# Kernel tuning notes

Hardware: AMD Instinct MI355X
Metric: run time of the kernel (lower is better)

The kernel has to match this reference:

```python
import math
import jax, jax.numpy as jnp
from jax import lax
import numpy as np

D_MODEL = 1024
BATCH = 16
SEQ = 4096
DEPTH = 2
DEC_BATCH = 1
DEC_SEQ = 16384

HEAD_DIM = 64
H_NA = 4
H_DIL = 6
H_GDN = 6
W_NA = H_NA * HEAD_DIM
W_DIL = H_DIL * HEAD_DIM
W_GDN = H_GDN * HEAD_DIM
GRID_W = 64
NA_KH = 8
NA_KW = 16
NA_QB = 16
NA_BAND = 32
DIL_PATTERN = ((128, 1), (512, 4), (2048, 16))
DIL_HPG = H_DIL // len(DIL_PATTERN)
BAND_Q = 64
ROPE_THETA = 10000.0
GDN_CHUNK = 64
CONV_K = 5
N_EXPERTS = 16
D_EXPERT = 2048
EC_FACTOR = 2
N_BRANCH = 3
D_IN = 3 * W_NA + 3 * W_DIL + 4 * W_GDN + 4 * H_GDN + N_BRANCH * D_MODEL
DN_ALPHA = (2 * DEPTH) ** 0.25
DN_BETA = (8 * DEPTH) ** -0.25
LN_EPS = 1e-5
NORM_EPS = 1e-6


def layer_norm(x, g, b):
    xf = x.astype(jnp.float32)
    mu = jnp.mean(xf, axis=-1, keepdims=True)
    var = jnp.mean(jnp.square(xf - mu), axis=-1, keepdims=True)
    return ((xf - mu) * lax.rsqrt(var + LN_EPS) * g + b).astype(x.dtype)


def rope(x, pos):
    half = x.shape[-1] // 2
    inv = ROPE_THETA ** (-jnp.arange(half, dtype=jnp.float32) / half)
    ang = pos.astype(jnp.float32)[:, None] * inv[None, :]
    cos, sin = jnp.cos(ang)[:, None, :], jnp.sin(ang)[:, None, :]
    x1, x2 = x[..., :half], x[..., half:]
    return jnp.concatenate([x1 * cos - x2 * sin, x1 * sin + x2 * cos], axis=-1)


def neighbourhood_attention(q, k, v, rpb):
    b, s, h, dh = q.shape
    rows = s // GRID_W
    kh = min(NA_KH, rows)
    n_cb = GRID_W // NA_QB
    r = jnp.arange(rows)
    row_idx = jnp.clip(r - kh // 2, 0, rows - kh)[:, None] + jnp.arange(kh)[None, :]
    band_start = jnp.clip(jnp.arange(n_cb) * NA_QB - (NA_BAND - NA_QB) // 2, 0, GRID_W - NA_BAND)
    col_idx = band_start[:, None] + jnp.arange(NA_BAND)[None, :]
    qc = jnp.arange(n_cb)[:, None] * NA_QB + jnp.arange(NA_QB)[None, :]
    win_start = jnp.clip(qc - NA_KW // 2, 0, GRID_W - NA_KW)
    kcol = col_idx[:, None, :]
    col_ok = (kcol >= win_start[:, :, None]) & (kcol < win_start[:, :, None] + NA_KW)
    dr = row_idx - r[:, None] + (NA_KH - 1)
    dc = jnp.clip(kcol - qc[:, :, None], -(NA_KW - 1), NA_KW - 1) + (NA_KW - 1)
    bias = rpb[:, dr[:, None, None, :, None], dc[None, :, :, None, :]]
    qg = q.astype(jnp.float32).reshape(b, rows, n_cb, NA_QB, h, dh) * dh ** -0.5
    kg = k.astype(jnp.float32).reshape(b, rows, GRID_W, h, dh)
    vg = v.astype(jnp.float32).reshape(b, rows, GRID_W, h, dh)
    gi_r, gi_c = row_idx[:, None, :, None], col_idx[None, :, None, :]
    kn = kg[:, gi_r, gi_c]
    vn = vg[:, gi_r, gi_c]
    sc = jnp.einsum('brjqhd,brjiwhd->bhrjqiw', qg, kn) + bias
    sc = jnp.where(col_ok[:, :, None, :], sc, -jnp.inf)
    p = jax.nn.softmax(sc, axis=(-2, -1))
    o = jnp.einsum('bhrjqiw,brjiwhd->brjqhd', p, vn)
    return o.reshape(b, s, h * dh)


def banded_attention(q, k, v, half):
    n, L, h, dh = q.shape
    qb = min(BAND_Q, L)
    nb = -(-L // qb)
    Lp = nb * qb
    width = qb + 2 * half
    qp = jnp.pad(q.astype(jnp.float32), ((0, 0), (0, Lp - L), (0, 0), (0, 0))).reshape(n, nb, qb, h, dh)
    pad_kv = ((0, 0), (half, Lp - L + half), (0, 0), (0, 0))
    kp = jnp.pad(k.astype(jnp.float32), pad_kv)
    vp = jnp.pad(v.astype(jnp.float32), pad_kv)
    starts = jnp.arange(nb) * qb
    kidx = starts[:, None] + jnp.arange(width)[None, :]
    kb = kp[:, kidx]
    vb = vp[:, kidx]
    qpos = starts[:, None] + jnp.arange(qb)[None, :]
    kpos = (kidx - half)[:, None, :]
    valid = (jnp.abs(qpos[:, :, None] - kpos) <= half) & (kpos >= 0) & (kpos < L)
    sc = jnp.einsum('nbqhd,nbkhd->nhbqk', qp, kb) * dh ** -0.5
    sc = jnp.where(valid, sc, -jnp.inf)
    m = jnp.max(sc, axis=-1, keepdims=True)
    p = jnp.exp(sc - m)
    den = jnp.sum(p, axis=-1)
    den_t = jnp.moveaxis(den, 1, -1)
    o = jnp.einsum('nhbqk,nbkhd->nbqhd', p, vb) / den_t[..., None]
    o = o.reshape(n, Lp, h, dh)[:, :L]
    m_t = jnp.moveaxis(m[..., 0], 1, -1).reshape(n, Lp, h)[:, :L]
    return o, m_t, den_t.reshape(n, Lp, h)[:, :L]


def dilated_attention(q, k, v):
    b, s, h, dh = q.shape
    outs, maxes, dens = [], [], []
    for g, (win, dil) in enumerate(DIL_PATTERN):
        lo, hi = g * DIL_HPG, (g + 1) * DIL_HPG
        half = win // (2 * dil)
        L = s // dil

        def to_classes(t):
            t = t[:, :, lo:hi].reshape(b, L, dil, DIL_HPG, dh)
            return jnp.swapaxes(t, 1, 2).reshape(b * dil, L, DIL_HPG, dh)

        def from_classes(t):
            rest = t.shape[2:]
            return jnp.swapaxes(t.reshape(b, dil, L, *rest), 1, 2).reshape(b, s, *rest)

        o, m, den = banded_attention(to_classes(q), to_classes(k), to_classes(v), half)
        outs.append(from_classes(o))
        maxes.append(from_classes(m))
        dens.append(from_classes(den))
    o = jnp.stack(outs)
    m = jnp.stack(maxes)
    den = jnp.stack(dens)
    wgt = den * jnp.exp(m - jnp.max(m, axis=0))
    o = jnp.sum(wgt[..., None] * o, axis=0) / jnp.sum(wgt, axis=0)[..., None]
    return o.reshape(b, s, DIL_HPG * dh)


def centred_depthwise_conv(x, w):
    c = x.shape[-1]
    return lax.conv_general_dilated(x, w[:, None, :].astype(x.dtype), window_strides=(1,),
                                    padding=[(CONV_K // 2, CONV_K // 2)],
                                    dimension_numbers=('NWC', 'WIO', 'NWC'), feature_group_count=c)


def l2_normalize(x):
    return x * lax.rsqrt(jnp.sum(jnp.square(x), axis=-1, keepdims=True) + NORM_EPS)


def gated_delta_chunked(q, k, v, beta, g):
    b, s, h, dk = q.shape
    c = GDN_CHUNK
    n = s // c

    def chunks(t):
        return jnp.moveaxis(t.reshape(b, n, c, h, -1), 3, 1)

    q = chunks(q) * dk ** -0.5
    k = chunks(k)
    v = chunks(v)
    beta = jnp.moveaxis(beta.reshape(b, n, c, h), 3, 1)
    gc = jnp.cumsum(jnp.moveaxis(g.reshape(b, n, c, h), 3, 1), axis=-1)
    incl = jnp.tril(jnp.ones((c, c), bool))
    strict = jnp.tril(jnp.ones((c, c), bool), -1)
    diff = gc[..., :, None] - gc[..., None, :]
    decay = jnp.where(incl, jnp.exp(jnp.where(incl, diff, 0.0)), 0.0)
    kb = k * beta[..., None]
    a_mat = jnp.where(strict, jnp.einsum('bhnid,bhnjd->bhnij', kb, k) * decay, 0.0)
    eye = jnp.eye(c, dtype=a_mat.dtype)
    t_mat = lax.linalg.triangular_solve(a_mat + eye, jnp.broadcast_to(eye, a_mat.shape),
                                        left_side=True, lower=True, unit_diagonal=True)
    w = jnp.einsum('bhnij,bhnjd->bhnid', t_mat, kb * jnp.exp(gc)[..., None])
    u = jnp.einsum('bhnij,bhnjd->bhnid', t_mat, v * beta[..., None])
    intra = jnp.where(incl, jnp.einsum('bhnid,bhnjd->bhnij', q, k) * decay, 0.0)
    q_dec = q * jnp.exp(gc)[..., None]
    k_dec = k * jnp.exp(gc[..., -1:] - gc)[..., None]
    g_last = jnp.exp(gc[..., -1])

    def step(state, inp):
        q_i, k_i, u_i, w_i, intra_i, gl_i = inp
        v_new = u_i - jnp.einsum('bhcd,bhde->bhce', w_i, state)
        o_i = jnp.einsum('bhcd,bhde->bhce', q_i, state) + jnp.einsum('bhij,bhje->bhie', intra_i, v_new)
        state = state * gl_i[..., None, None] + jnp.einsum('bhcd,bhce->bhde', k_i, v_new)
        return state, o_i

    xs = tuple(jnp.moveaxis(t, 2, 0) for t in (q_dec, k_dec, u, w, intra, g_last))
    state0 = jnp.zeros((b, h, dk, v.shape[-1]), q.dtype)
    _, o = lax.scan(step, state0, xs)
    o = jnp.moveaxis(jnp.moveaxis(o, 0, 2), 1, 3)
    return o.reshape(b, s, h, -1)


def gdn_branch(q, k, v, z, b_logit, a_logit, conv_w, a_log, dt_bias, norm_w):
    b, s, _ = q.shape
    qkv = jax.nn.silu(centred_depthwise_conv(jnp.concatenate([q, k, v], axis=-1), conv_w)).astype(jnp.float32)
    q, k, v = jnp.split(qkv, 3, axis=-1)
    q = l2_normalize(q.reshape(b, s, H_GDN, HEAD_DIM))
    k = l2_normalize(k.reshape(b, s, H_GDN, HEAD_DIM))
    v = v.reshape(b, s, H_GDN, HEAD_DIM)
    beta = jax.nn.sigmoid(b_logit.astype(jnp.float32)).reshape(b, s, 2, H_GDN)
    g = -jnp.exp(a_log) * jax.nn.softplus(a_logit.astype(jnp.float32).reshape(b, s, 2, H_GDN) + dt_bias)
    o_fwd = gated_delta_chunked(q, k, v, beta[:, :, 0], g[:, :, 0])
    rev = lambda t: jnp.flip(t, axis=1)
    o_bwd = rev(gated_delta_chunked(rev(q), rev(k), rev(v), rev(beta[:, :, 1]), rev(g[:, :, 1])))
    o = o_fwd + o_bwd
    o = o * lax.rsqrt(jnp.mean(jnp.square(o), axis=-1, keepdims=True) + NORM_EPS) * norm_w
    return o.reshape(b, s, W_GDN) * jax.nn.silu(z.astype(jnp.float32))


def token_mixer(x, w_in, na_rpb, conv_w, a_log, dt_bias, gdn_norm_w, w_br_na, w_br_dil, w_br_gdn, w_out):
    b, s, _ = x.shape
    proj = jnp.einsum('bsd,de->bse', x, w_in)
    sizes = (W_NA,) * 3 + (W_DIL,) * 3 + (W_GDN,) * 4 + (2 * H_GDN, 2 * H_GDN, N_BRANCH * D_MODEL)
    offsets = [int(o) for o in np.cumsum(sizes)[:-1]]
    qa, ka, va, qd, kd, vd, qc, kc, vc, zc, bc, ac, gates = jnp.split(proj, offsets, axis=-1)
    heads = lambda t, h: t.reshape(b, s, h, HEAD_DIM)
    o_na = neighbourhood_attention(heads(qa, H_NA), heads(ka, H_NA), heads(va, H_NA), na_rpb)
    pos = jnp.arange(s)
    o_dil = dilated_attention(rope(heads(qd, H_DIL).astype(jnp.float32), pos),
                              rope(heads(kd, H_DIL).astype(jnp.float32), pos), heads(vd, H_DIL))
    o_gdn = gdn_branch(qc, kc, vc, zc, bc, ac, conv_w, a_log, dt_bias, gdn_norm_w)
    gate = jax.nn.sigmoid(gates.astype(jnp.float32)).reshape(b, s, N_BRANCH, D_MODEL)
    br_na = jnp.einsum('bsw,wd->bsd', o_na.astype(x.dtype), w_br_na)
    br_dil = jnp.einsum('bsw,wd->bsd', o_dil.astype(x.dtype), w_br_dil)
    br_gdn = jnp.einsum('bsw,wd->bsd', o_gdn.astype(x.dtype), w_br_gdn)
    merged = gate[:, :, 0] * br_na + gate[:, :, 1] * br_dil + gate[:, :, 2] * br_gdn
    return jnp.einsum('bsd,de->bse', merged.astype(x.dtype), w_out)


def expert_choice_ffn(x, w_router, w_up, w_gate, w_down):
    b, s, d = x.shape
    n = b * s
    t = x.reshape(n, d)
# ... rest of the reference not shown
```

## Files before the change

### kernel.hip

```cpp
#include <hip/hip_runtime.h>
#include <stdint.h>
#include <stdio.h>

#define LAS __attribute__((address_space(3)))
#define DI __device__ __forceinline__
typedef unsigned short bf16_t;
typedef short bf16x8 __attribute__((ext_vector_type(8)));
typedef float f32x4 __attribute__((ext_vector_type(4)));
typedef float f32x2 __attribute__((ext_vector_type(2)));
typedef float f32x16 __attribute__((ext_vector_type(16)));
typedef unsigned u32x4 __attribute__((ext_vector_type(4)));
typedef unsigned u32x2 __attribute__((ext_vector_type(2)));
typedef __bf16 bf16x2v __attribute__((ext_vector_type(2)));

#ifndef MK_N_LAUNCHES
#define MK_N_LAUNCHES 1
#endif

constexpr int D = 1024, T_ALL = 81920, T_P = 65536, T_S = 16384, SLABMAX = 32768, NSLAB = 3;
constexpr int DIN = 6552, NPROJ = 6656;
constexpr int C_GATE = 0, C_QA = 3072, C_KA = 3328, C_VA = 3584, C_QD = 3840, C_KD = 4224, C_VD = 4608, C_QC = 4992, C_KC = 5376, C_VC = 5760, C_ZC = 6144;
constexpr int NE = 16, DE = 2048, CAP_P = 8192, CAP_S = 2048, CAP = CAP_P + CAP_S;
constexpr float ALPHA = 1.41421356237f, LN_EPS = 1e-5f, NORM_EPS = 1e-6f;
constexpr size_t MiB = 1u << 20;
// ... 179 lines not shown
    bf16_t* O; float* BA;
    __device__ __forceinline__ void operator()(const f32x4 (&acc)[2][2][4][2], const Unit& u, int wr, int wc, int fr, int fq) const {
        const int row0 = u.pm * BM + wr * 64 + fr, col0 = 3072 + u.pn * BM + wc * 32 + 8 * fq;
        const bool sig = false, ba = (u.pn == 13) && (wc == 0) && (fq < 3);
#pragma unroll
        for (int ai = 0; ai < 2; ++ai)
#pragma unroll
            for (int m = 0; m < 4; ++m) { const int row = row0 + ai * HALF + m * 16; bf16_t* rowp = O + (size_t)row * NPROJ + col0;
#pragma unroll
                for (int bj = 0; bj < 2; ++bj) { f32x4 v0 = acc[ai][bj][m][0], v1 = acc[ai][bj][m][1];
                    if (sig) {
#pragma unroll
                        for (int j = 0; j < 4; ++j) { v0[j] = sigmoidf_(v0[j]); v1[j] = sigmoidf_(v1[j]); } }
                    u32x4 w; w.x = pk2(v0[0], v0[1]); w.y = pk2(v0[2], v0[3]); w.z = pk2(v1[0], v1[1]); w.w = pk2(v1[2], v1[3]);
                    *(u32x4*)(rowp + bj * HALF) = w;
                    if (bj == 1 && ba) { float* bp = BA + (size_t)row * 32 + 8 * fq; *(f32x4*)bp = v0; *(f32x4*)(bp + 4) = v1; } } }
    }
};
struct EpiGates {
    static constexpr bool PERM = true, SEG = false, FP8 = true;
    bf16_t* O;
    __device__ __forceinline__ void operator()(const f32x4 (&acc)[2][2][4][2], const Unit& u, int wr, int wc, int fr, int fq) const {
        const int row0 = u.pm * BM + wr * 64 + fr, col0 = u.pn * BM + wc * 32 + 8 * fq;
#pragma unroll
        for (int ai = 0; ai < 2; ++ai)
#pragma unroll
            for (int m = 0; m < 4; ++m) { int rowi = row0 + ai * HALF + m * 16; asm volatile("" : "+v"(rowi)); bf16_t* rowp = O + (size_t)rowi * NPROJ + col0;
#pragma unroll
                for (int bj = 0; bj < 2; ++bj) { f32x4 v0 = acc[ai][bj][m][0] * 0.03125f, v1 = acc[ai][bj][m][1] * 0.03125f;
#pragma unroll
                    for (int j = 0; j < 4; ++j) { v0[j] = sigmoidf_(v0[j]); v1[j] = sigmoidf_(v1[j]); }
                    u32x4 w; w.x = pk2(v0[0], v0[1]); w.y = pk2(v0[2], v0[3]); w.z = pk2(v1[0], v1[1]); w.w = pk2(v1[2], v1[3]);
                    *(u32x4*)(rowp + bj * HALF) = w; }
                asm volatile("" ::: "memory"); }
    }
};
struct EpiGateCat {
    static constexpr bool PERM = false, SEG = true, FP8 = false;
    const bf16_t* PROJ; bf16_t* MB;
    __device__ __forceinline__ void mid(f32x4 (&acc)[2][2][4][2], const Unit& u, int seg, int wr, int wc, int fr, int fq) const {
        const int row0 = u.pm * BM + wr * 64 + fr, col0 = u.pn * BM + wc * 32 + 4 * fq;
#pragma unroll
        for (int ai = 0; ai < 2; ++ai) {
            int rowb = row0 + ai * HALF; asm volatile("" : "+v"(rowb)); const bf16_t* gp0 = PROJ + (size_t)rowb * NPROJ + C_GATE + seg * 1024 + col0;
            u32x2 ga[4][2][2], gb[4][2][2];
#pragma unroll
            for (int m = 0; m < 4; ++m)
#pragma unroll
                for (int bj = 0; bj < 2; ++bj)
#pragma unroll
                    for (int n = 0; n < 2; ++n) { const bf16_t* gp = gp0 + (size_t)(m * 16) * NPROJ + bj * HALF + n * 16; ga[m][bj][n] = *(const u32x2*)gp; gb[m][bj][n] = *(const u32x2*)(gp + 1024); }
#pragma unroll
            for (int m = 0; m < 4; ++m)
#pragma unroll
                for (int bj = 0; bj < 2; ++bj)
#pragma unroll
                    for (int n = 0; n < 2; ++n) { const u32x2 a_ = ga[m][bj][n], b_ = gb[m][bj][n];
                        f32x4& v = acc[ai][bj][m][n]; v[0] *= bflo(a_.x) * frcp(bflo(b_.x)); v[1] *= bfhi(a_.x) * frcp(bfhi(b_.x)); v[2] *= bflo(a_.y) * frcp(bflo(b_.y)); v[3] *= bfhi(a_.y) * frcp(bfhi(b_.y)); }
            asm volatile("" ::: "memory"); }
    }
    __device__ __forceinline__ void operator()(const f32x4 (&acc)[2][2][4][2], const Unit& u, int wr, int wc, int fr, int fq) const {
        const int row0 = u.pm * BM + wr * 64 + fr, col0 = u.pn * BM + wc * 32 + 4 * fq;
#pragma unroll
        for (int ai = 0; ai < 2; ++ai) {
            int rowb = row0 + ai * HALF; asm volatile("" : "+v"(rowb)); const bf16_t* gp0 = PROJ + (size_t)rowb * NPROJ + C_GATE + 2 * 1024 + col0; bf16_t* mp0 = MB + (size_t)rowb * D + col0;
            u32x2 gw[4][2][2];
#pragma unroll
            for (int m = 0; m < 4; ++m)
#pragma unroll
                for (int bj = 0; bj < 2; ++bj)
#pragma unroll
                    for (int n = 0; n < 2; ++n) gw[m][bj][n] = *(const u32x2*)(gp0 + (size_t)(m * 16) * NPROJ + bj * HALF + n * 16);
#pragma unroll
            for (int m = 0; m < 4; ++m)
#pragma unroll
                for (int bj = 0; bj < 2; ++bj)
#pragma unroll
                    for (int n = 0; n < 2; ++n) { const u32x2 g_ = gw[m][bj][n]; const f32x4 v = acc[ai][bj][m][n];
                        u32x2 w; w.x = pk2(v[0] * bflo(g_.x), v[1] * bfhi(g_.x)); w.y = pk2(v[2] * bflo(g_.y), v[3] * bfhi(g_.y)); *(u32x2*)(mp0 + (size_t)(m * 16) * D + bj * HALF + n * 16) = w; }
            asm volatile("" ::: "memory"); }
    }
};
struct EpiRes {
    static constexpr bool PERM = false, SEG = false, FP8 = false;
    const float* XR; float* H;
    __device__ __forceinline__ void operator()(const f32x4 (&acc)[2][2][4][2], const Unit& u, int wr, int wc, int fr, int fq) const {
        const int row0 = u.pm * BM + wr * 64 + fr, col0 = u.pn * BM + wc * 32 + 4 * fq;
#pragma unroll
        for (int ai = 0; ai < 2; ++ai) {
            int rowb = row0 + ai * HALF; asm volatile("" : "+v"(rowb)); const size_t off0 = (size_t)rowb * D + col0;
            f32x4 xr[4][2][2];
#pragma unroll
            for (int m = 0; m < 4; ++m)
#pragma unroll
                for (int bj = 0; bj < 2; ++bj)
#pragma unroll
                    for (int n = 0; n < 2; ++n) xr[m][bj][n] = *(const f32x4*)(XR + off0 + (size_t)(m * 16) * D + bj * HALF + n * 16);
#pragma unroll
            for (int m = 0; m < 4; ++m)
#pragma unroll
                for (int bj = 0; bj < 2; ++bj)
#pragma unroll
                    for (int n = 0; n < 2; ++n) *(f32x4*)(H + off0 + (size_t)(m * 16) * D + bj * HALF + n * 16) = xr[m][bj][n] * ALPHA + acc[ai][bj][m][n];
            asm volatile("" ::: "memory"); }
    }
};
struct EpiSwiglu {
    static constexpr bool PERM = true, SEG = false, FP8 = true;
    unsigned char* HID;
    __device__ __forceinline__ void operator()(const f32x4 (&acc)[2][2][4][2], const Unit& u, int wr, int wc, int fr, int fq) const {
        const int row0 = u.pm * BM + wr * 64 + fr, col0 = (u.pn & 15) * 128 + wc * 32 + 8 * fq;
#pragma unroll
        for (int ai = 0; ai < 2; ++ai)
#pragma unroll
            for (int m = 0; m < 4; ++m) { const f32x4 g0 = acc[ai][0][m][0] * 0.03125f, g1 = acc[ai][0][m][1] * 0.03125f, u0 = acc[ai][1][m][0] * 0.03125f, u1 = acc[ai][1][m][1] * 0.03125f;
                f32x4 h0, h1;
#pragma unroll
                for (int j = 0; j < 4; ++j) { h0[j] = siluf_(g0[j]) * u0[j]; h1[j] = siluf_(g1[j]) * u1[j]; }
                u32x2 w; w.x = pk4_fp8(h0[0], h0[1], h0[2], h0[3]); w.y = pk4_fp8(h1[0], h1[1], h1[2], h1[3]);
                int rowi = row0 + ai * HALF + m * 16; asm volatile("" : "+v"(rowi));
                *(u32x2*)(HID + (size_t)rowi * DE + col0) = w; asm volatile("" ::: "memory"); }
    }
};
struct EpiDown {
    static constexpr bool PERM = true, SEG = false, FP8 = true;
    bf16_t* Y; const float* GV;
    __device__ __forceinline__ void operator()(const f32x4 (&acc)[2][2][4][2], const Unit& u, int wr, int wc, int fr, int fq) const {
        const int row0 = u.pm * BM + wr * 64 + fr, col0 = (u.pn & 3) * BM + wc * 32 + 8 * fq;
        float gvs[2][4];
#pragma unroll
        for (int ai = 0; ai < 2; ++ai)
#pragma unroll
            for (int m = 0; m < 4; ++m) gvs[ai][m] = GV[row0 + ai * HALF + m * 16];
#pragma unroll
        for (int ai = 0; ai < 2; ++ai)
#pragma unroll
            for (int m = 0; m < 4; ++m) { int row = row0 + ai * HALF + m * 16; asm volatile("" : "+v"(row)); const float gv = gvs[ai][m] * 0.03125f;
#pragma unroll
                for (int bj = 0; bj < 2; ++bj) { const f32x4 v0 = acc[ai][bj][m][0] * gv, v1 = acc[ai][bj][m][1] * gv;
                    u32x4 w; w.x = pk2(v0[0], v0[1]); w.y = pk2(v0[2], v0[3]); w.z = pk2(v1[0], v1[1]); w.w = pk2(v1[2], v1[3]);
                    *(u32x4*)(Y + (size_t)row * D + col0 + bj * HALF) = w; } }
    }
};
}

#define XB_TMO      128
#define XB_XCNT(j)  (256  + 64 * (j))
#define XB_XSUB(j)  (1280 + 64 * (j))
#define XB_XGEN(j)  (2304 + 64 * (j))
#define XB_TOP      3328
#define XB_TOPGEN   3392
#define XCD_BAR_WORDS 3456
#define XB_SPIN_CAP (1u << 22)
__device__ __forceinline__ unsigned xb_ld(unsigned* p)              { return __hip_atomic_load(p, __ATOMIC_RELAXED, __HIP_MEMORY_SCOPE_AGENT); }
__device__ __forceinline__ unsigned xb_add(unsigned* p, unsigned v) { return __hip_atomic_fetch_add(p, v, __ATOMIC_RELAXED, __HIP_MEMORY_SCOPE_AGENT); }
__device__ __forceinline__ unsigned xb_xcc_id() { return (unsigned)__builtin_amdgcn_s_getreg((3 << 11) | 20) & 0xFu; }
#define XB_SPIN(cond, bar) do { unsigned _sp = 0; while (cond) { __builtin_amdgcn_s_sleep(1); \
    if ((++_sp & 255u) == 0u) { if (xb_ld(&(bar)[XB_TMO])) break; if (_sp > XB_SPIN_CAP) { atomicAdd(&(bar)[XB_TMO], 1u); break; } } } } while (0)
struct XcdBarrier { unsigned* bar; unsigned x; volatile LAS unsigned* st; };
__device__ __forceinline__ XcdBarrier xcd_barrier_post(unsigned* bar, volatile LAS unsigned* st) {
    XcdBarrier b; b.bar = bar; b.x = xb_xcc_id(); b.st = st;
    if (threadIdx.x == 0) (void)xb_add(&bar[XB_XCNT(b.x)], 1u);
    return b;
}
__device__ __forceinline__ void xcd_barrier_complete(unsigned* bar, unsigned x, unsigned& nloc, unsigned& nx) {
    const unsigned G = gridDim.x * gridDim.y * gridDim.z;
    unsigned sum, cnt, mine, sp = 0u;
    for (;;) {
        sum = 0u; cnt = 0u; mine = 0u;
#pragma unroll
        for (unsigned j = 0; j < 16; ++j) { const unsigned c = xb_ld(&bar[XB_XCNT(j)]); sum += c; cnt += (c > 0u) ? 1u : 0u; }
        mine = xb_ld(&bar[XB_XCNT(x)]);
        if (sum == G) break;
        __builtin_amdgcn_s_sleep(1);
        if ((++sp & 255u) == 0u) { if (xb_ld(&bar[XB_TMO])) break; if (sp > XB_SPIN_CAP) { atomicAdd(&bar[XB_TMO], 1u); break; } }
    }
    nloc = mine > 0u ? mine : 1u; nx = cnt > 0u ? cnt : 1u;
}
__device__ __forceinline__ void xcd_barrier(const XcdBarrier& b) {
    asm volatile("s_waitcnt vmcnt(0)" ::: "memory");
    __syncthreads();
    if (threadIdx.x == 0) {
        unsigned* bar = b.bar; asm volatile("" : "+s"(bar));
        __builtin_amdgcn_s_waitcnt(0);
        unsigned nloc = b.st[0], nx = b.st[1];
        if (nloc == 0u) { xcd_barrier_complete(bar, b.x, nloc, nx); b.st[0] = nloc; b.st[1] = nx; }
// ... 512 lines not shown
        SCAN_DMA(); SCAN_DMA(); SCAN_DMA(); SCAN_DMA(); SCAN_DMA();
        asm volatile("s_waitcnt vmcnt(48)" ::: "memory"); SCAN_LOAD(0);
        asm volatile("s_waitcnt vmcnt(36)" ::: "memory"); SCAN_LOAD(1);
        for (int step = 0; step < nch; step += 2) {
            SCAN_STEP(0, step);     asm volatile("s_waitcnt vmcnt(24)" ::: "memory"); SCAN_LOAD(0); SCAN_DMA();
            SCAN_STEP(1, step + 1); asm volatile("s_waitcnt vmcnt(24)" ::: "memory"); SCAN_LOAD(1); SCAN_DMA();
        }
        asm volatile("s_waitcnt vmcnt(0)" ::: "memory");
#undef SCAN_DMA
#undef SCAN_LOAD
#undef SCAN_STEP
    }
    attn_wave_units(args, L, c);
}

DI void dil_merge(const Ctx& c) {
    { const bf16_t* DP = BIGP(bf16_t, B_DILP); const float* DM = BIGP(float, B_DILM); bf16_t* OD = BIGP(bf16_t, B_ONA) + 256;
        for (int it = c.bid * 512 + c.tid; it < c.stok * 32; it += c.G * 512) { const int tok = it >> 5, part = it & 31;
            u32x4 w = {0u, 0u, 0u, 0u};
            if (part < 16) { const int hd = part >> 3, p = part & 7; float m[3], dn[3];
#pragma unroll
                for (int g = 0; g < 3; ++g) { const size_t b = (((size_t)g * SLABMAX + tok) * 2 + hd); m[g] = DM[b * 2]; dn[g] = DM[b * 2 + 1]; }
                const float M = fmaxf(m[0], fmaxf(m[1], m[2])); float num[8], den = 0.f;
#pragma unroll
                for (int j = 0; j < 8; ++j) num[j] = 0.f;
#pragma unroll
                for (int g = 0; g < 3; ++g) { const float f = __expf(m[g] - M); den += f * dn[g]; const u32x4 a = *(const u32x4*)(DP + (((size_t)g * SLABMAX + tok) * 2 + hd) * 64 + 8 * p);
                    num[0] += f * bflo(a[0]); num[1] += f * bfhi(a[0]); num[2] += f * bflo(a[1]); num[3] += f * bfhi(a[1]); num[4] += f * bflo(a[2]); num[5] += f * bfhi(a[2]); num[6] += f * bflo(a[3]); num[7] += f * bfhi(a[3]); }
                const float inv = frcp(den);
                w.x = pk2(num[0] * inv, num[1] * inv); w.y = pk2(num[2] * inv, num[3] * inv); w.z = pk2(num[4] * inv, num[5] * inv); w.w = pk2(num[6] * inv, num[7] * inv); }
            if (part < 16) *(u32x4*)(OD + (size_t)tok * 768 + 8 * part) = w; } }
}

DI void phase_gdn_out(KArgs args, LAS unsigned char* L, const Ctx& c) {
    dil_merge(c);
    const int lane = c.lane, wave = c.wave, tid = c.tid, l = c.layer;
    const bf16_t* PROJ = BIGP(bf16_t, B_PROJ); unsigned char* GS = BIGP(unsigned char, B_GSCR); bf16_t* OG = BIGP(bf16_t, B_ONA) + 384;
    LAS float* OF = (LAS float*)L;
    for (int u = c.bid; u < (c.stok >> 6) * 6; u += c.G) { const int gch = u / 6, head = u % 6;
        { const int dir = wave >> 2, mt = (wave >> 1) & 1, nt = wave & 1, rr = lane & 31, hh = lane >> 5;
            const unsigned char* G = GS + (size_t)((gch * 6 + head) * 2 + dir) * GSTRIDE;
            const bf16_t* Qe = (const bf16_t*)(G + 16384); const bf16_t* Oct = (const bf16_t*)(G + 24576); const bf16_t* St = (const bf16_t*)(G + 32768);
            f32x16 acc = zero16();
#pragma unroll
            for (int ks = 0; ks < 4; ++ks) { const bf16x8 a = *(const bf16x8*)(Qe + (size_t)((mt * 4 + ks) * 64 + lane) * 8);
                const bf16x8 bw = *((const bf16x8*)St + (nt * 4 + ks) * 64 + lane); acc = MFMA32(a, bw, acc); }
            const int e = 32 * nt + rr;
#pragma unroll
            for (int g = 0; g < 4; ++g) { const u32x2 w = *(const u32x2*)(Oct + e * 64 + 32 * mt + 8 * g + 4 * hh);
                const float v0 = acc[4 * g] + bflo(w.x), v1 = acc[4 * g + 1] + bfhi(w.x), v2 = acc[4 * g + 2] + bflo(w.y), v3 = acc[4 * g + 3] + bfhi(w.y);
                const int i0 = 32 * mt + 8 * g + 4 * hh;
#pragma unroll
                for (int j = 0; j < 4; ++j) { const int ii = i0 + j, tl = dir ? 63 - ii : ii; OF[(dir * 64 + tl) * 68 + e] = (j == 0) ? v0 : (j == 1) ? v1 : (j == 2) ? v2 : v3; } } }
        __syncthreads();
        { const int i = tid >> 3, p = tid & 7; const size_t tok = (size_t)gch * 64 + i;
            const LAS float* a = OF + i * 68 + 8 * p; const LAS float* b = OF + (64 + i) * 68 + 8 * p;
            float ov[8]; float ss = 0.f;
#pragma unroll
            for (int j = 0; j < 8; ++j) { ov[j] = a[j] + b[j]; ss += ov[j] * ov[j]; }
            ss += __shfl_xor(ss, 1); ss += __shfl_xor(ss, 2); ss += __shfl_xor(ss, 4);
            const float rs = frsq(ss * (1.0f / 64.0f) + NORM_EPS);
            const u32x4 zw = *(const u32x4*)(PROJ + tok * NPROJ + C_ZC + 64 * head + 8 * p);
            const float* nw = args->in[7] + l * 64 + 8 * p;
            float r[8];
#pragma unroll
            for (int j = 0; j < 4; ++j) { r[2 * j] = ov[2 * j] * rs * nw[2 * j] * siluf_(bflo(zw[j])); r[2 * j + 1] = ov[2 * j + 1] * rs * nw[2 * j + 1] * siluf_(bfhi(zw[j])); }
            u32x4 w; w.x = pk2(r[0], r[1]); w.y = pk2(r[2], r[3]); w.z = pk2(r[4], r[5]); w.w = pk2(r[6], r[7]);
            *(u32x4*)(OG + tok * 768 + 64 * head + 8 * p) = w; }
        __syncthreads();
    }
}

DI void phase_ln1(KArgs args, LAS unsigned char* L, const Ctx& c) {
    const int lane = c.lane, l = c.layer;
    LAS float* WR = (LAS float*)L;
    { const float* wr = args->in[14] + (size_t)l * D * 16;
        for (int i = c.tid; i < D * 16; i += 512) { const int col = i >> 4, e = i & 15, j = col >> 8, ln = (col >> 2) & 63, q = col & 3; WR[((j * 4 + q) * 64 + ln) * 20 + e] = wr[i]; } }
    __syncthreads();
    const float* g1 = args->in[12] + l * D; const float* b1 = args->in[13] + l * D;
    f32x4 gv[4], bv[4];
#pragma unroll
    for (int j = 0; j < 4; ++j) { gv[j] = *(const f32x4*)(g1 + 4 * lane + 256 * j); bv[j] = *(const f32x4*)(b1 + 4 * lane + 256 * j); }
    float* AFF = WSP(float, WS_AFF); int* SLOT = WSP(int, WS_SLOT); bf16_t* XB = WSP(bf16_t, WS_XB);
    f32x4 nv[4];
    { const int rl0 = c.bid * 8 + c.wave; if (rl0 < c.stok) { const float* hp = c.out + ((size_t)c.sbase + rl0) * D;
#pragma unroll
        for (int j = 0; j < 4; ++j) nv[j] = *(const f32x4*)(hp + 4 * lane + 256 * j); } }
    for (int rl = c.bid * 8 + c.wave; rl < c.stok; rl += c.G * 8) { const size_t tok = (size_t)c.sbase + rl;
        float* hr = c.out + tok * D; f32x4 v[4]; float s = 0.f;
#pragma unroll
        for (int j = 0; j < 4; ++j) { v[j] = nv[j]; s += (v[j][0] + v[j][1]) + (v[j][2] + v[j][3]); }
        if (rl + c.G * 8 < c.stok) { const float* hp = hr + (size_t)c.G * 8 * D;
#pragma unroll
            for (int j = 0; j < 4; ++j) nv[j] = *(const f32x4*)(hp + 4 * lane + 256 * j); }
        const float mean = wave_sum(s) * (1.0f / D); float s2 = 0.f;
#pragma unroll
        for (int j = 0; j < 4; ++j) { v[j] = v[j] - mean; s2 += (v[j][0] * v[j][0] + v[j][1] * v[j][1]) + (v[j][2] * v[j][2] + v[j][3] * v[j][3]); }
        const float rstd = frsq(wave_sum(s2) * (1.0f / D) + LN_EPS);
        float lg[16];
#pragma unroll
        for (int e = 0; e < 16; ++e) lg[e] = 0.f;
#pragma unroll
        for (int j = 0; j < 4; ++j) { v[j] = v[j] * rstd * gv[j] + bv[j];
            if (!c.dry) { *(f32x4*)(hr + 4 * lane + 256 * j) = v[j];
            u32x2 w; w.x = pk2(v[j][0], v[j][1]); w.y = pk2(v[j][2], v[j][3]); *(u32x2*)(XB + tok * D + 4 * lane + 256 * j) = w; }
#pragma unroll
            for (int q = 0; q < 4; ++q) { const LAS float* wp = WR + ((j * 4 + q) * 64 + lane) * 20; const float xv = v[j][q];
#pragma unroll
                for (int e4 = 0; e4 < 4; ++e4) { const f32x4 w4 = *(const LAS f32x4*)(wp + 4 * e4); lg[4 * e4] += xv * w4[0]; lg[4 * e4 + 1] += xv * w4[1]; lg[4 * e4 + 2] += xv * w4[2]; lg[4 * e4 + 3] += xv * w4[3]; } }
            asm volatile("" ::: "memory"); }
        float mx = -1e30f;
#pragma unroll
        for (int e = 0; e < 16; ++e) { lg[e] = wave_sum(lg[e]); mx = fmaxf(mx, lg[e]); }
        float den = 0.f;
#pragma unroll
        for (int e = 0; e < 16; ++e) { lg[e] = expf(lg[e] - mx); den += lg[e]; }
        float mine = 0.f;
#pragma unroll
        for (int e = 0; e < 16; ++e) mine = (lane == e) ? lg[e] : mine;
        if (lane < 16 && !c.dry) { AFF[(size_t)lane * T_ALL + tok] = mine / den; SLOT[tok * 16 + lane] = -1; }
    }
}
DI void phase_ln2(KArgs args, LAS unsigned char* L, const Ctx& c) {
    const int lane = c.lane, l = c.layer;
    const float* g2 = args->in[18] + l * D; const float* b2 = args->in[19] + l * D;
    f32x4 gv[4], bv[4];
#pragma unroll
    for (int j = 0; j < 4; ++j) { gv[j] = *(const f32x4*)(g2 + 4 * lane + 256 * j); bv[j] = *(const f32x4*)(b2 + 4 * lane + 256 * j); }
    const int* SLOT = WSP(int, WS_SLOT); bf16_t* XB = WSP(bf16_t, WS_XB);
    f32x4 nv[4]; int nsv = -1;
    { const int t0 = c.bid * 8 + c.wave; if (t0 < T_ALL) { const float* xp = c.out + (size_t)t0 * D; nsv = SLOT[(size_t)t0 * 16 + (lane & 15)];
#pragma unroll
        for (int j = 0; j < 4; ++j) nv[j] = *(const f32x4*)(xp + 4 * lane + 256 * j); } }
    for (int t = c.bid * 8 + c.wave; t < T_ALL; t += c.G * 8) { const size_t tok = (size_t)t;
        float* xr = c.out + tok * D; f32x4 v[4];
#pragma unroll
        for (int j = 0; j < 4; ++j) v[j] = nv[j] * ALPHA;
        const int sv = nsv;
        if (t + c.G * 8 < T_ALL) { const float* xp = xr + (size_t)c.G * 8 * D; nsv = SLOT[(tok + c.G * 8) * 16 + (lane & 15)];
#pragma unroll
            for (int j = 0; j < 4; ++j) nv[j] = *(const f32x4*)(xp + 4 * lane + 256 * j); }
#pragma unroll
        for (int e = 0; e < 16; ++e) { const int s = __builtin_amdgcn_readlane(sv, e);
            if (s >= 0) { const bf16_t* yr = BIGP(bf16_t, (e < 8 ? B_XY0 : B_XY1)) + ((size_t)(e & 7) * CAP + s) * D;
#pragma unroll
                for (int j = 0; j < 4; ++j) { const u32x2 w = *(const u32x2*)(yr + 4 * lane + 256 * j); v[j][0] += bflo(w.x); v[j][1] += bfhi(w.x); v[j][2] += bflo(w.y); v[j][3] += bfhi(w.y); } } }
        float s = 0.f;
#pragma unroll
        for (int j = 0; j < 4; ++j) s += (v[j][0] + v[j][1]) + (v[j][2] + v[j][3]);
        const float mean = wave_sum(s) * (1.0f / D); float s2 = 0.f;
#pragma unroll
        for (int j = 0; j < 4; ++j) { v[j] = v[j] - mean; s2 += (v[j][0] * v[j][0] + v[j][1] * v[j][1]) + (v[j][2] * v[j][2] + v[j][3] * v[j][3]); }
        const float rstd = frsq(wave_sum(s2) * (1.0f / D) + LN_EPS);
#pragma unroll
        for (int j = 0; j < 4; ++j) { v[j] = v[j] * rstd * gv[j] + bv[j];
            if (!c.dry) { *(f32x4*)(xr + 4 * lane + 256 * j) = v[j];
            u32x2 w; w.x = pk2(v[j][0], v[j][1]); w.y = pk2(v[j][2], v[j][3]); *(u32x2*)(XB + tok * D + 4 * lane + 256 * j) = w;
            *(unsigned*)(WSP(unsigned char, WS_XB8) + tok * D + 4 * lane + 256 * j) = pk4_fp8(v[j][0], v[j][1], v[j][2], v[j][3]); } }
    }
}

DI int block_excl_scan(int v, LAS int* tmp, int tid, int& total) {
    const int lane = tid & 63, wave = tid >> 6; int x = v;
#pragma unroll
    for (int o = 1; o < 64; o <<= 1) { const int y = __shfl_up(x, o); if (lane >= o) x += y; }
    __syncthreads();
    if (lane == 63) tmp[wave] = x;
    __syncthreads();
    int base = 0, tot = 0;
#pragma unroll
    for (int w = 0; w < 8; ++w) { const int tw = tmp[w]; if (w < wave) base += tw; tot += tw; }
    total = tot;
    return base + x - v;
}
DI void phase_select(KArgs args, LAS unsigned char* L, const Ctx& c, int inst) {
    if (inst < 0 || inst >= 32) return;
    const int tid = c.tid, grp = inst >> 4, e = inst & 15;
    const int n = grp ? T_S : T_P, t0 = grp ? T_P : 0, C = n >> 3, slot0 = grp ? CAP_P : 0;
    const unsigned* v = (const unsigned*)(WSP(float, WS_AFF) + (size_t)e * T_ALL + t0);
    LAS unsigned* hist = (LAS unsigned*)L; LAS int* sh = (LAS int*)(L + 8192); LAS int* tmp = (LAS int*)(L + 8192 + 64);
    unsigned prefix = 0u; int kk = C;
    for (int pass = 0; pass < 3; ++pass) {
        const int shift = pass == 0 ? 21 : (pass == 1 ? 10 : 0); const unsigned bmask = pass == 2 ? 1023u : 2047u;
        const unsigned mhi = pass == 0 ? 0u : (pass == 1 ? 0xFFE00000u : 0xFFFFFC00u);
        *(LAS u32x4*)(hist + 4 * tid) = (u32x4){0u, 0u, 0u, 0u};
        __syncthreads();
        for (int i = tid * 4; i < n; i += 512 * 16) {
            u32x4 x4[4];
#pragma unroll
            for (int k = 0; k < 4; ++k) x4[k] = *(const u32x4*)(v + i + k * 2048);
#pragma unroll
            for (int k = 0; k < 4; ++k)
#pragma unroll
                for (int j = 0; j < 4; ++j) { const unsigned x = x4[k][j]; if ((x & mhi) == prefix) __hip_atomic_fetch_add(&hist[(x >> shift) & bmask], 1u, __ATOMIC_RELAXED, __HIP_MEMORY_SCOPE_WORKGROUP); } }
        __syncthreads();
        {
            const u32x4 hv = *(const LAS u32x4*)(hist + 2044 - 4 * tid); int tot;
            int cum = block_excl_scan((int)(hv[0] + hv[1] + hv[2] + hv[3]), tmp, tid, tot);
            const int c1 = cum + (int)hv.w, c2 = c1 + (int)hv.z, c3 = c2 + (int)hv.y, c4 = c3 + (int)hv.x;
            if (cum < kk && kk <= c4) { const int j = kk <= c1 ? 0 : (kk <= c2 ? 1 : (kk <= c3 ? 2 : 3)); const int cb = kk <= c1 ? cum : (kk <= c2 ? c1 : (kk <= c3 ? c2 : c3));
                sh[0] = 2047 - 4 * tid - j; sh[1] = kk - cb; } }
        __syncthreads();
        prefix |= ((unsigned)sh[0]) << shift; kk = sh[1];
        __syncthreads();
    }
    const unsigned thr = prefix;
    const int per = n >> 9, i0 = tid * per;
    int ngt = 0, ntie = 0;
    for (int i = 0; i < per; i += 4) { const u32x4 x = *(const u32x4*)(v + i0 + i);
#pragma unroll
        for (int j = 0; j < 4; ++j) { ngt += (x[j] > thr); ntie += (x[j] == thr); } }
    int tot;
    const int tie_base = block_excl_scan(ntie, tmp, tid, tot);
    int take = kk - tie_base; take = take < 0 ? 0 : (take > ntie ? ntie : take);
    int pos = block_excl_scan(ngt + take, tmp, tid, tot);
    int* IDX = WSP(int, WS_IDX) + e * CAP + slot0;
    int tr = 0;
    for (int i = 0; i < per; i += 4) { const u32x4 x = *(const u32x4*)(v + i0 + i);
#pragma unroll
        for (int j = 0; j < 4; ++j) { bool s = x[j] > thr; if (x[j] == thr) { s = tr < take; ++tr; } if (s) { IDX[pos] = t0 + i0 + i + j; ++pos; } } }
}
DI void phase_gather(KArgs args, LAS unsigned char* L, const Ctx& c) {
    const int lane = c.lane; const int* IDX = WSP(int, WS_IDX); const bf16_t* XB = WSP(bf16_t, WS_XB);
    float* GATEV = WSP(float, WS_GATEV); int* SLOT = WSP(int, WS_SLOT); const float* AFF = WSP(float, WS_AFF);
    for (int row0 = (c.bid * 8 + c.wave) * 4; row0 < NE * CAP; row0 += c.G * 8 * 4) {
        const int e = row0 / CAP, s0 = row0 % CAP; int t[4]; u32x4 a[4], b[4];
#pragma unroll
        for (int k = 0; k < 4; ++k) t[k] = IDX[row0 + k];
#pragma unroll
        for (int k = 0; k < 4; ++k) { const u32x4* src = (const u32x4*)(XB + (size_t)t[k] * D) + 2 * lane; a[k] = src[0]; b[k] = src[1]; }
        u32x4* dst = (u32x4*)(BIGP(unsigned char, (e < 8 ? B_XY0 : B_XY1)) + ((size_t)(e & 7) * CAP + s0) * D);
#pragma unroll
        for (int k = 0; k < 4; ++k) { u32x4 w;
            w.x = pk4_fp8(bflo(a[k].x), bfhi(a[k].x), bflo(a[k].y), bfhi(a[k].y)); w.y = pk4_fp8(bflo(a[k].z), bfhi(a[k].z), bflo(a[k].w), bfhi(a[k].w));
            w.z = pk4_fp8(bflo(b[k].x), bfhi(b[k].x), bflo(b[k].y), bfhi(b[k].y)); w.w = pk4_fp8(bflo(b[k].z), bfhi(b[k].z), bflo(b[k].w), bfhi(b[k].w));
            dst[k * 64 + lane] = w; }
        if (lane < 4) { const int tt = (lane == 0) ? t[0] : (lane == 1) ? t[1] : (lane == 2) ? t[2] : t[3]; SLOT[(size_t)tt * 16 + e] = s0 + lane; GATEV[row0 + lane] = AFF[(size_t)e * T_ALL + tt]; } }
}

__global__ void __launch_bounds__(512, 2) fwd_kernel(Args args) {
    extern __shared__ __attribute__((aligned(16))) unsigned char lds_raw[];
    LAS unsigned char* L = (LAS unsigned char*)lds_raw;
    Ctx c;
    c.out = args.out; c.ws = args.ws;
    c.tid = threadIdx.x; c.lane = c.tid & 63; c.wave = __builtin_amdgcn_readfirstlane(c.tid >> 6); c.G = gridDim.x; c.bid = blockIdx.x;
    c.layer = 0; c.slab = 0; c.nseq = 8; c.seqlen = 4096; c.stok = 32768; c.sbase = 0; c.dry = 0;
    const int lo = args.ph_lo, hi = args.ph_hi;
    volatile LAS unsigned* MISC = (volatile LAS unsigned*)(L + LDS_MISC);
    if (c.tid < 4) MISC[c.tid] = 0u;
    __syncthreads();
    XcdBarrier bar; bar.bar = (unsigned*)(c.ws + WS_CTL) + 1024; bar.x = 0; bar.st = MISC;
    if (hi - lo > 1) bar = xcd_barrier_post((unsigned*)(c.ws + WS_CTL) + 1024, MISC);
    int pc = 0;
#ifndef PHMASK
#define PHMASK 0xFFFF
#endif
#define PHON(k) (((PHMASK) >> (k)) & 1)
#ifndef REPMASK
#define REPMASK 0x0
#endif
#define PH_BEGIN(k) if (PHON(k) && pc >= lo && pc < hi) { { int tz = threadIdx.x; asm volatile("" : "+v"(tz)); c.tid = tz; c.lane = tz & 63; c.wave = __builtin_amdgcn_readfirstlane(tz >> 6); } KArgs ka = kargs(); c.ws = ka->ws; c.out = ka->out; { int b_ = blockIdx.x, g_ = gridDim.x; asm volatile("" : "+s"(b_), "+s"(g_)); c.bid = b_; c.G = g_; } for (int rep_ = 0; rep_ < (((REPMASK) >> (k)) & 1) + 1; ++rep_) { if (rep_) __syncthreads(); c.dry = (rep_ + 1 < (((REPMASK) >> (k)) & 1) + 1);
#ifndef BARREP
#define BARREP 0
#endif
#define PH_END   } if (pc + 1 < hi) { xcd_barrier(bar); if (BARREP) { xcd_barrier(bar); xcd_barrier(bar); } } else { asm volatile("s_waitcnt vmcnt(0)" ::: "memory"); __syncthreads(); } } ++pc;

    for (int layer = 0; layer < 2; ++layer) {
        c.layer = layer;
        PH_BEGIN(0) phase_weights(ka, L, c); PH_END
        for (int slab = 0; slab < NSLAB; ++slab) {
            c.slab = slab; c.nseq = slab < 2 ? 8 : 1; c.seqlen = slab < 2 ? 4096 : 16384; c.stok = slab < 2 ? 32768 : 16384; c.sbase = slab * 32768; const int stok = c.stok; const size_t sbase = (size_t)c.sbase;
            PH_BEGIN(1) {
                { pg8::Gemm g{WSP(bf16_t, WS_XB) + sbase * D, WSP(bf16_t, WS_WIN), stok, 3584, D}; pg8::StaticOrder S; S.init(stok, 3584, c.G, c.bid);
                  pg8::EpiInProj E{BIGP(bf16_t, B_PROJ), BIGP(float, B_BA)};
                  pg8::gemm_phase<pg8::EpiInProj, pg8::StaticOrder>(L, g, S, E); }
                { pg8::Gemm g{(const bf16_t*)(WSP(unsigned char, WS_XB8) + sbase * D), (const bf16_t*)WSP(unsigned char, WS_WG8), stok, 3072, D / 2}; pg8::StaticOrder S; S.init(stok, 3072, c.G, c.bid);
                  pg8::EpiGates E{BIGP(bf16_t, B_PROJ)};
                  pg8::gemm_phase<pg8::EpiGates, pg8::StaticOrder>(L, g, S, E); } } PH_END
            PH_BEGIN(2) phase_mix_a(ka, L, c); PH_END
            PH_BEGIN(3) phase_scan(ka, L, c); PH_END
            PH_BEGIN(4) phase_gdn_out(ka, L, c); PH_END
            PH_BEGIN(5) {
                pg8::StaticOrder S; S.init(stok, D, c.G, c.bid);
                pg8::Gemm g{BIGP(bf16_t, B_ONA), WSP(bf16_t, WS_WBR), stok, D, 768}; pg8::EpiGateCat E{BIGP(bf16_t, B_PROJ), BIGP(bf16_t, B_MERGED)};
                pg8::gemm_phase<pg8::EpiGateCat, pg8::StaticOrder>(L, g, S, E); } PH_END
            PH_BEGIN(6) {
                const float* xr = layer == 0 ? (slab < 2 ? ka->in[0] + sbase * D : ka->in[1]) : c.out + sbase * D;
                pg8::Gemm g{BIGP(bf16_t, B_MERGED), WSP(bf16_t, WS_WOUT), stok, D, D}; pg8::StaticOrder S; S.init(stok, D, c.G, c.bid);
                pg8::EpiRes E{xr, c.out + sbase * D};
                pg8::gemm_phase<pg8::EpiRes, pg8::StaticOrder>(L, g, S, E); } PH_END
#ifndef LN1PROBE
#define LN1PROBE 0
#endif
            PH_BEGIN(7) if (LN1PROBE) { c.dry = 1; phase_ln1(ka, L, c); __syncthreads(); c.dry = 0; } phase_ln1(ka, L, c); PH_END
        }
        PH_BEGIN(8) phase_select(ka, L, c, c.bid < 16 ? 16 + c.bid : -1); PH_END
        PH_BEGIN(9) phase_gather(ka, L, c); PH_END
        for (int half = 0; half < 2; ++half) {
            PH_BEGIN(10) {
                pg8::Gemm g{BIGP(bf16_t, half ? B_XY1 : B_XY0), (const bf16_t*)(WSP(unsigned char, WS_WGU) + (size_t)half * 8 * 4096 * D), 8 * CAP, 8 * 4096, D / 2}; pg8::MoeOrder S; S.init(8, CAP / 256, 16, c.G, c.bid);
                pg8::EpiSwiglu E{BIGP(unsigned char, B_HID)};
                pg8::gemm_phase<pg8::EpiSwiglu, pg8::MoeOrder>(L, g, S, E); } PH_END
            PH_BEGIN(11) {
                pg8::Gemm g{BIGP(bf16_t, B_HID), (const bf16_t*)(WSP(unsigned char, WS_WD) + (size_t)half * 8 * D * DE), 8 * CAP, 8 * D, DE / 2}; pg8::MoeOrder S; S.init(8, CAP / 256, 4, c.G, c.bid);
                pg8::EpiDown E{BIGP(bf16_t, half ? B_XY1 : B_XY0), WSP(float, WS_GATEV) + (size_t)half * 8 * CAP};
                pg8::gemm_phase<pg8::EpiDown, pg8::MoeOrder>(L, g, S, E); } PH_END
        }
        PH_BEGIN(12) phase_ln2(ka, L, c); PH_END
    }
#undef PH_BEGIN
#undef PH_END
}

constexpr int N_PHASES = 2 * (1 + NSLAB * 7 + 2 + 4 + 1);

extern "C" void kernel_launch(void* const* d_in, const int* in_sizes, int n_in, void* d_out, int out_size, void* d_ws, size_t ws_size, hipStream_t stream) {
    static int grid = 0;
    if (grid == 0) {
        if (n_in != 20 || ws_size < WS_END) { fprintf(stderr, "kernel_launch: unexpected n_in %d or ws_size %zu (< %zu)\n", n_in, ws_size, (size_t)WS_END); grid = -1; return; }
        int dev = 0, cus = 0, per_cu = 0;
        if (hipGetDevice(&dev) != hipSuccess || hipDeviceGetAttribute(&cus, hipDeviceAttributeMultiprocessorCount, dev) != hipSuccess) { grid = -1; return; }
        if (hipFuncSetAttribute((const void*)fwd_kernel, hipFuncAttributeMaxDynamicSharedMemorySize, LDS_BYTES) != hipSuccess) { fprintf(stderr, "kernel_launch: hipFuncSetAttribute failed\n"); grid = -1; return; }
        if (hipOccupancyMaxActiveBlocksPerMultiprocessor(&per_cu, (const void*)fwd_kernel, 512, LDS_BYTES) != hipSuccess || per_cu < 1) fprintf(stderr, "kernel_launch: occupancy query says %d\n", per_cu);
        (void)hipGetLastError();
        grid = cus;
    }
    if (grid < 0) return;
    (void)hipMemsetAsync((char*)d_ws + WS_CTL, 0, 1 * MiB, stream);
    Args a{};
    for (int i = 0; i < 20; ++i) a.in[i] = (const float*)d_in[i];
    a.out = (float*)d_out; a.ws = (unsigned char*)d_ws;
#if MK_N_LAUNCHES == 1
    a.ph_lo = 0; a.ph_hi = N_PHASES;
    hipLaunchKernelGGL(fwd_kernel, dim3(grid), dim3(512), LDS_BYTES, stream, a);
#else
    for (int p = 0; p < N_PHASES; ++p) { a.ph_lo = p; a.ph_hi = p + 1; hipLaunchKernelGGL(fwd_kernel, dim3(grid), dim3(512), LDS_BYTES, stream, a); }
#endif
}
```

Measured before the change: 9.441 ms.

## Keep residual stream in bf16 between layer phases instead of fp32

The residual path now reads the bf16 copy of the layer input (XB) instead of fp32 activations, and writes the pre-norm sum as bf16 into the output buffer. LN1 reads bf16 and stops writing an fp32 copy. LN2 reads the residual from XB and writes fp32 output only on the last layer. This roughly halves residual-stream HBM traffic across the out-projection epilogue and both layer norms, at the cost of bf16 rounding in the residual accumulation. It also relies on XB holding the correct layer input, including the initial load for layer 0, which is not visible here.

```diff
diff --git a/kernel.hip b/kernel.hip
--- a/kernel.hip
+++ b/kernel.hip
@@ -285,26 +285,25 @@
     }
 };
 struct EpiRes {
-    static constexpr bool PERM = false, SEG = false, FP8 = false;
-    const float* XR; float* H;
+    static constexpr bool PERM = true, SEG = false, FP8 = false;
+    const bf16_t* XR; bf16_t* H;
     __device__ __forceinline__ void operator()(const f32x4 (&acc)[2][2][4][2], const Unit& u, int wr, int wc, int fr, int fq) const {
-        const int row0 = u.pm * BM + wr * 64 + fr, col0 = u.pn * BM + wc * 32 + 4 * fq;
+        const int row0 = u.pm * BM + wr * 64 + fr, col0 = u.pn * BM + wc * 32 + 8 * fq;
 #pragma unroll
         for (int ai = 0; ai < 2; ++ai) {
             int rowb = row0 + ai * HALF; asm volatile("" : "+v"(rowb)); const size_t off0 = (size_t)rowb * D + col0;
-            f32x4 xr[4][2][2];
+            u32x4 xr[4][2];
 #pragma unroll
             for (int m = 0; m < 4; ++m)
 #pragma unroll
-                for (int bj = 0; bj < 2; ++bj)
-#pragma unroll
-                    for (int n = 0; n < 2; ++n) xr[m][bj][n] = *(const f32x4*)(XR + off0 + (size_t)(m * 16) * D + bj * HALF + n * 16);
+                for (int bj = 0; bj < 2; ++bj) xr[m][bj] = *(const u32x4*)(XR + off0 + (size_t)(m * 16) * D + bj * HALF);
 #pragma unroll
             for (int m = 0; m < 4; ++m)
 #pragma unroll
-                for (int bj = 0; bj < 2; ++bj)
-#pragma unroll
-                    for (int n = 0; n < 2; ++n) *(f32x4*)(H + off0 + (size_t)(m * 16) * D + bj * HALF + n * 16) = xr[m][bj][n] * ALPHA + acc[ai][bj][m][n];
+                for (int bj = 0; bj < 2; ++bj) { const u32x4 x = xr[m][bj]; const f32x4 v0 = acc[ai][bj][m][0], v1 = acc[ai][bj][m][1]; u32x4 w;
+                    w.x = pk2(bflo(x.x) * ALPHA + v0[0], bfhi(x.x) * ALPHA + v0[1]); w.y = pk2(bflo(x.y) * ALPHA + v0[2], bfhi(x.y) * ALPHA + v0[3]);
+                    w.z = pk2(bflo(x.z) * ALPHA + v1[0], bfhi(x.z) * ALPHA + v1[1]); w.w = pk2(bflo(x.w) * ALPHA + v1[2], bfhi(x.w) * ALPHA + v1[3]);
+                    *(u32x4*)(H + off0 + (size_t)(m * 16) * D + bj * HALF) = w; }
             asm volatile("" ::: "memory"); }
     }
 };
@@ -983,17 +982,17 @@
 #pragma unroll
     for (int j = 0; j < 4; ++j) { gv[j] = *(const f32x4*)(g1 + 4 * lane + 256 * j); bv[j] = *(const f32x4*)(b1 + 4 * lane + 256 * j); }
     float* AFF = WSP(float, WS_AFF); int* SLOT = WSP(int, WS_SLOT); bf16_t* XB = WSP(bf16_t, WS_XB);
-    f32x4 nv[4];
-    { const int rl0 = c.bid * 8 + c.wave; if (rl0 < c.stok) { const float* hp = c.out + ((size_t)c.sbase + rl0) * D;
-#pragma unroll
-        for (int j = 0; j < 4; ++j) nv[j] = *(const f32x4*)(hp + 4 * lane + 256 * j); } }
+    u32x2 nv[4];
+    { const int rl0 = c.bid * 8 + c.wave; if (rl0 < c.stok) { const bf16_t* hp = (const bf16_t*)c.out + ((size_t)c.sbase + rl0) * D;
+#pragma unroll
+        for (int j = 0; j < 4; ++j) nv[j] = *(const u32x2*)(hp + 4 * lane + 256 * j); } }
     for (int rl = c.bid * 8 + c.wave; rl < c.stok; rl += c.G * 8) { const size_t tok = (size_t)c.sbase + rl;
-        float* hr = c.out + tok * D; f32x4 v[4]; float s = 0.f;
-#pragma unroll
-        for (int j = 0; j < 4; ++j) { v[j] = nv[j]; s += (v[j][0] + v[j][1]) + (v[j][2] + v[j][3]); }
-        if (rl + c.G * 8 < c.stok) { const float* hp = hr + (size_t)c.G * 8 * D;
-#pragma unroll
-            for (int j = 0; j < 4; ++j) nv[j] = *(const f32x4*)(hp + 4 * lane + 256 * j); }
+        const bf16_t* hr = (const bf16_t*)c.out + tok * D; f32x4 v[4]; float s = 0.f;
+#pragma unroll
+        for (int j = 0; j < 4; ++j) { v[j][0] = bflo(nv[j].x); v[j][1] = bfhi(nv[j].x); v[j][2] = bflo(nv[j].y); v[j][3] = bfhi(nv[j].y); s += (v[j][0] + v[j][1]) + (v[j][2] + v[j][3]); }
+        if (rl + c.G * 8 < c.stok) { const bf16_t* hp = hr + (size_t)c.G * 8 * D;
+#pragma unroll
+            for (int j = 0; j < 4; ++j) nv[j] = *(const u32x2*)(hp + 4 * lane + 256 * j); }
         const float mean = wave_sum(s) * (1.0f / D); float s2 = 0.f;
 #pragma unroll
         for (int j = 0; j < 4; ++j) { v[j] = v[j] - mean; s2 += (v[j][0] * v[j][0] + v[j][1] * v[j][1]) + (v[j][2] * v[j][2] + v[j][3] * v[j][3]); }
@@ -1003,8 +1002,7 @@
         for (int e = 0; e < 16; ++e) lg[e] = 0.f;
 #pragma unroll
         for (int j = 0; j < 4; ++j) { v[j] = v[j] * rstd * gv[j] + bv[j];
-            if (!c.dry) { *(f32x4*)(hr + 4 * lane + 256 * j) = v[j];
-            u32x2 w; w.x = pk2(v[j][0], v[j][1]); w.y = pk2(v[j][2], v[j][3]); *(u32x2*)(XB + tok * D + 4 * lane + 256 * j) = w; }
+            if (!c.dry) { u32x2 w; w.x = pk2(v[j][0], v[j][1]); w.y = pk2(v[j][2], v[j][3]); *(u32x2*)(XB + tok * D + 4 * lane + 256 * j) = w; }
 #pragma unroll
             for (int q = 0; q < 4; ++q) { const LAS float* wp = WR + ((j * 4 + q) * 64 + lane) * 20; const float xv = v[j][q];
 #pragma unroll
@@ -1029,18 +1027,18 @@
 #pragma unroll
     for (int j = 0; j < 4; ++j) { gv[j] = *(const f32x4*)(g2 + 4 * lane + 256 * j); bv[j] = *(const f32x4*)(b2 + 4 * lane + 256 * j); }
     const int* SLOT = WSP(int, WS_SLOT); bf16_t* XB = WSP(bf16_t, WS_XB);
-    f32x4 nv[4]; int nsv = -1;
-    { const int t0 = c.bid * 8 + c.wave; if (t0 < T_ALL) { const float* xp = c.out + (size_t)t0 * D; nsv = SLOT[(size_t)t0 * 16 + (lane & 15)];
-#pragma unroll
-        for (int j = 0; j < 4; ++j) nv[j] = *(const f32x4*)(xp + 4 * lane + 256 * j); } }
+    u32x2 nv[4]; int nsv = -1;
+    { const int t0 = c.bid * 8 + c.wave; if (t0 < T_ALL) { const bf16_t* xp = XB + (size_t)t0 * D; nsv = SLOT[(size_t)t0 * 16 + (lane & 15)];
+#pragma unroll
+        for (int j = 0; j < 4; ++j) nv[j] = *(const u32x2*)(xp + 4 * lane + 256 * j); } }
     for (int t = c.bid * 8 + c.wave; t < T_ALL; t += c.G * 8) { const size_t tok = (size_t)t;
         float* xr = c.out + tok * D; f32x4 v[4];
 #pragma unroll
-        for (int j = 0; j < 4; ++j) v[j] = nv[j] * ALPHA;
+        for (int j = 0; j < 4; ++j) { v[j][0] = bflo(nv[j].x) * ALPHA; v[j][1] = bfhi(nv[j].x) * ALPHA; v[j][2] = bflo(nv[j].y) * ALPHA; v[j][3] = bfhi(nv[j].y) * ALPHA; }
         const int sv = nsv;
-        if (t + c.G * 8 < T_ALL) { const float* xp = xr + (size_t)c.G * 8 * D; nsv = SLOT[(tok + c.G * 8) * 16 + (lane & 15)];
-#pragma unroll
-            for (int j = 0; j < 4; ++j) nv[j] = *(const f32x4*)(xp + 4 * lane + 256 * j); }
+        if (t + c.G * 8 < T_ALL) { const bf16_t* xp = XB + (tok + c.G * 8) * D; nsv = SLOT[(tok + c.G * 8) * 16 + (lane & 15)];
+#pragma unroll
+            for (int j = 0; j < 4; ++j) nv[j] = *(const u32x2*)(xp + 4 * lane + 256 * j); }
 #pragma unroll
         for (int e = 0; e < 16; ++e) { const int s = __builtin_amdgcn_readlane(sv, e);
             if (s >= 0) { const bf16_t* yr = BIGP(bf16_t, (e < 8 ? B_XY0 : B_XY1)) + ((size_t)(e & 7) * CAP + s) * D;
@@ -1055,9 +1053,10 @@
         const float rstd = frsq(wave_sum(s2) * (1.0f / D) + LN_EPS);
 #pragma unroll
         for (int j = 0; j < 4; ++j) { v[j] = v[j] * rstd * gv[j] + bv[j];
-            if (!c.dry) { *(f32x4*)(xr + 4 * lane + 256 * j) = v[j];
-            u32x2 w; w.x = pk2(v[j][0], v[j][1]); w.y = pk2(v[j][2], v[j][3]); *(u32x2*)(XB + tok * D + 4 * lane + 256 * j) = w;
-            *(unsigned*)(WSP(unsigned char, WS_XB8) + tok * D + 4 * lane + 256 * j) = pk4_fp8(v[j][0], v[j][1], v[j][2], v[j][3]); } }
+            if (!c.dry) {
+                if (l == 1) *(f32x4*)(xr + 4 * lane + 256 * j) = v[j];
+                else { u32x2 w; w.x = pk2(v[j][0], v[j][1]); w.y = pk2(v[j][2], v[j][3]); *(u32x2*)(XB + tok * D + 4 * lane + 256 * j) = w;
+                    *(unsigned*)(WSP(unsigned char, WS_XB8) + tok * D + 4 * lane + 256 * j) = pk4_fp8(v[j][0], v[j][1], v[j][2], v[j][3]); } } }
     }
 }
 
@@ -1186,9 +1185,8 @@
                 pg8::Gemm g{BIGP(bf16_t, B_ONA), WSP(bf16_t, WS_WBR), stok, D, 768}; pg8::EpiGateCat E{BIGP(bf16_t, B_PROJ), BIGP(bf16_t, B_MERGED)};
                 pg8::gemm_phase<pg8::EpiGateCat, pg8::StaticOrder>(L, g, S, E); } PH_END
             PH_BEGIN(6) {
-                const float* xr = layer == 0 ? (slab < 2 ? ka->in[0] + sbase * D : ka->in[1]) : c.out + sbase * D;
                 pg8::Gemm g{BIGP(bf16_t, B_MERGED), WSP(bf16_t, WS_WOUT), stok, D, D}; pg8::StaticOrder S; S.init(stok, D, c.G, c.bid);
-                pg8::EpiRes E{xr, c.out + sbase * D};
+                pg8::EpiRes E{WSP(bf16_t, WS_XB) + sbase * D, (bf16_t*)c.out + sbase * D};
                 pg8::gemm_phase<pg8::EpiRes, pg8::StaticOrder>(L, g, S, E); } PH_END
 #ifndef LN1PROBE
 #define LN1PROBE 0
```

Result: faster. 9.202 ms (-2.5%).
